# Optimization experiments

Hardware: AMD Instinct MI355X
Metric: run time of the kernel (lower is better)

Reference implementation:

```python
import math
import jax, jax.numpy as jnp
from jax import lax

D_MODEL = 1024
BATCH = 4
SEQ = 8192
DEPTH = 4

CTX_LEN = 256
GRID_W = 64
N_EVEN = (DEPTH + 1) // 2
N_ODD = DEPTH // 2
EPS = 1e-6
N_MOD = 6
D_FF = 4 * D_MODEL
C_HYENA = D_MODEL // 2
HYENA_ORDER = 2
HYENA_SHORT_W = 3
N_BANDS = 16
FILTER_EMB = 1 + 2 * N_BANDS
FILTER_HIDDEN = 64
DECAY_MIN = math.log(100.0) / 1.5
DECAY_MAX = math.log(100.0) / 0.3
DIFF_HEAD_DIM = 64
DIFF_V_DIM = 2 * DIFF_HEAD_DIM
DIFF_HEADS = (D_MODEL // 2) // DIFF_V_DIM
C_DIFF = DIFF_HEADS * DIFF_V_DIM
QK_WIDTH = DIFF_HEADS * 2 * DIFF_HEAD_DIM
HY_WIDTH = 3 * C_HYENA
D_EVEN_IN = HY_WIDTH + 2 * QK_WIDTH + C_DIFF
EVEN_SPLITS = (HY_WIDTH, HY_WIDTH + QK_WIDTH, HY_WIDTH + 2 * QK_WIDTH)
KV_START = HY_WIDTH + QK_WIDTH
ROPE_AXIS = DIFF_HEAD_DIM // 2
ROPE_BASE = 10000.0
Q_BLOCK = 128
D_RNN = 1280
RG_BLOCKS = 16
RG_BS = D_RNN // RG_BLOCKS
RG_CONV_W = 4
RG_CONV_LEFT = 2
RG_C = 8.0


def rms_norm(x, g):
    xf = x.astype(jnp.float32)
    y = xf * lax.rsqrt(jnp.mean(xf * xf, axis=-1, keepdims=True) + EPS)
    return (y * g.astype(jnp.float32)).astype(x.dtype)


def modulate(x, g, shift, scale):
    return rms_norm(x, g) * (1.0 + scale) + shift


def ada_mod(cond, w, b, n):
    m = jax.nn.silu(cond) @ w[:, :n * D_MODEL] + b[:n * D_MODEL]
    return jnp.split(m, n, axis=-1)


def dw_conv(x, w, b, left):
    width, L = w.shape[0], x.shape[1]
    xp = jnp.pad(x, ((0, 0), (left, width - 1 - left), (0, 0)))
    return sum(w[j] * xp[:, j:j + L] for j in range(width)) + b


def sq_relu_mlp(x, w1, w2):
    return jnp.square(jax.nn.relu(x @ w1)) @ w2


def hyena_filters(L, w1, b1, w2, b2, w3, b3, freq, decay):
    t = jnp.arange(L, dtype=jnp.float32) / L
    bands = jnp.arange(1, N_BANDS + 1, dtype=jnp.float32)
    ang = 2.0 * math.pi * t[:, None] * bands
    feats = jnp.concatenate([t[:, None], jnp.cos(ang), jnp.sin(ang)], axis=-1)
    h = jnp.sin(freq * (feats @ w1 + b1))
    h = jnp.sin(freq * (h @ w2 + b2))
    h = (h @ w3 + b3).reshape(L, HYENA_ORDER, 2, C_HYENA)
    h = h * jnp.exp(-t[:, None, None, None] * jnp.abs(decay))
    hf, hb = h[:, :, 0], h[:, :, 1]
    return jnp.concatenate([hf, jnp.zeros_like(hf[:1]), hb[:0:-1]], axis=0)


def fft_long_conv(u, k_hat, bias):
    L = u.shape[1]
    U = jnp.fft.rfft(u.astype(jnp.float32), n=2 * L, axis=1)
    y = jnp.fft.irfft(U * k_hat, n=2 * L, axis=1)[:, :L]
    return (y + u * bias).astype(u.dtype)


def hyena_mix(u3, short_w, short_b, hy_bias, fparams):
    L = u3.shape[1]
    u3 = dw_conv(u3, short_w, short_b, 1)
    v, x1, x2 = jnp.split(u3, 3, axis=-1)
    k_hat = jnp.fft.rfft(hyena_filters(L, *fparams), axis=0)
    z = x1 * fft_long_conv(v, k_hat[:, 0], hy_bias[0])
    z = x2 * fft_long_conv(z, k_hat[:, 1], hy_bias[1])
    return z


def axial_rope(x, rows, cols):
    freqs = ROPE_BASE ** (-jnp.arange(0, ROPE_AXIS, 2, dtype=jnp.float32) / ROPE_AXIS)

    def rot(xa, pos):
        ang = pos[:, None] * freqs
        cos = jnp.cos(ang)[:, None, None, :]
        sin = jnp.sin(ang)[:, None, None, :]
        a1, a2 = jnp.split(xa, 2, axis=-1)
        return jnp.concatenate([a1 * cos - a2 * sin, a2 * cos + a1 * sin], axis=-1)

    out = jnp.concatenate([rot(x[..., :ROPE_AXIS], rows), rot(x[..., ROPE_AXIS:], cols)], axis=-1)
    return out.astype(x.dtype)


def diff_attend(q, k, v, lam):
    s = jnp.einsum('bqhjd,bkhjd->bhjqk', q, k).astype(jnp.float32) * (DIFF_HEAD_DIM ** -0.5)
    p = jax.nn.softmax(s, axis=-1)
    a = p[:, :, 0] - lam * p[:, :, 1]
    return jnp.einsum('bhqk,bkhe->bqhe', a.astype(v.dtype), v)


def diff_heads_out(o, subln_g, lam_init):
    B, L = o.shape[:2]
    return (rms_norm(o, subln_g) * (1.0 - lam_init)).reshape(B, L, C_DIFF)


def even_mixer(h_ctx, h_lat, rows, cols, w_in, w_out, short_w, short_b,
               f_w1, f_b1, f_w2, f_b2, f_w3, f_b3, f_freq, f_decay, hy_bias,
               lq1, lk1, lq2, lk2, subln_g, lam_init, ctx_out):
    B, L, _ = h_lat.shape
    Lc = h_ctx.shape[1]
    fparams = (f_w1, f_b1, f_w2, f_b2, f_w3, f_b3, f_freq, f_decay)
    lam = jnp.exp(jnp.sum(lq1 * lk1)) - jnp.exp(jnp.sum(lq2 * lk2)) + lam_init
    qk_shape = (DIFF_HEADS, 2, DIFF_HEAD_DIM)
    u_lat, q_lat, k_lat, v_lat = jnp.split(h_lat @ w_in, EVEN_SPLITS, axis=-1)
    q_lat = axial_rope(q_lat.reshape(B, L, *qk_shape), rows, cols)
    k_lat = axial_rope(k_lat.reshape(B, L, *qk_shape), rows, cols)
    v_lat = v_lat.reshape(B, L, DIFF_HEADS, DIFF_V_DIM)
    if ctx_out:
        u_ctx, q_ctx, k_ctx, v_ctx = jnp.split(h_ctx @ w_in, EVEN_SPLITS, axis=-1)
        q_ctx = q_ctx.reshape(B, Lc, *qk_shape)
    else:
        k_ctx, v_ctx = jnp.split(h_ctx @ w_in[:, KV_START:], 2, axis=-1)
    k_ctx = k_ctx.reshape(B, Lc, *qk_shape)
    v_ctx = v_ctx.reshape(B, Lc, DIFF_HEADS, DIFF_V_DIM)
    k_all = jnp.concatenate([k_lat, k_ctx], axis=1)
    v_all = jnp.concatenate([v_lat, v_ctx], axis=1)
    n_blk = L // Q_BLOCK
    q_blocks = jnp.moveaxis(q_lat.reshape(B, n_blk, Q_BLOCK, *qk_shape), 1, 0)
    o_lat = lax.map(lambda qb: diff_attend(qb, k_all, v_all, lam), q_blocks)
    o_lat = jnp.moveaxis(o_lat, 0, 1).reshape(B, L, DIFF_HEADS, DIFF_V_DIM)
    y_lat = jnp.concatenate([hyena_mix(u_lat, short_w, short_b, hy_bias, fparams),
                             diff_heads_out(o_lat, subln_g, lam_init)], axis=-1) @ w_out
    if not ctx_out:
        return None, y_lat
    o_ctx = diff_attend(q_ctx, k_ctx, v_ctx, lam)
    y_ctx = jnp.concatenate([hyena_mix(u_ctx, short_w, short_b, hy_bias, fparams),
                             diff_heads_out(o_ctx, subln_g, lam_init)], axis=-1) @ w_out
    return y_ctx, y_lat


def rglru_gates(xc, wa, ba, wx, bx, lam):
    B, L, _ = xc.shape
    xb = xc.reshape(B, L, RG_BLOCKS, RG_BS)
    r = jax.nn.sigmoid(jnp.einsum('blnc,ncd->blnd', xb, wa).reshape(B, L, D_RNN) + ba)
    i = jax.nn.sigmoid(jnp.einsum('blnc,ncd->blnd', xb, wx).reshape(B, L, D_RNN) + bx)
    log_a = -RG_C * r.astype(jnp.float32) * jax.nn.softplus(-lam.astype(jnp.float32))
    a = jnp.exp(log_a)
    b = jnp.sqrt(-jnp.expm1(2.0 * log_a)) * (i * xc).astype(jnp.float32)
    return a, b


def _combine(left, right):
    return (left[0] * right[0], right[0] * left[1] + right[1])


def linear_scan(a, b, h0):
    A, Bc = lax.associative_scan(_combine, (a, b), axis=1)
    return Bc if h0 is None else Bc + A * h0[:, None, :]


def odd_mixer(h_ctx, h_lat, w_in, w_out, conv_w, conv_b, wa, ba, wx, bx, lam, ctx_out):
    g_lat, x_lat = jnp.split(h_lat @ w_in, 2, axis=-1)
    if ctx_out:
        g_ctx, x_ctx = jnp.split(h_ctx @ w_in, 2, axis=-1)
    else:
        x_ctx = h_ctx @ w_in[:, D_RNN:]
    x_ctx = dw_conv(x_ctx, conv_w, conv_b, RG_CONV_LEFT)
    x_lat = dw_conv(x_lat, conv_w, conv_b, RG_CONV_LEFT)
    h_lat_dirs, h_ctx_dirs = [], []
    for d in range(2):
        flip = (lambda t: jnp.flip(t, axis=1)) if d == 1 else (lambda t: t)
        a_c, b_c = rglru_gates(flip(x_ctx), wa[d], ba[d], wx[d], bx[d], lam[d])
        h_c = linear_scan(a_c, b_c, None)
        a_l, b_l = rglru_gates(flip(x_lat), wa[d], ba[d], wx[d], bx[d], lam[d])
        h_lat_dirs.append(flip(linear_scan(a_l, b_l, h_c[:, -1])))
        if ctx_out:
            h_ctx_dirs.append(flip(h_c))
    y_lat = ((h_lat_dirs[0] + h_lat_dirs[1]).astype(g_lat.dtype) * jax.nn.gelu(g_lat)) @ w_out
    if not ctx_out:
        return None, y_lat
    y_ctx = ((h_ctx_dirs[0] + h_ctx_dirs[1]).astype(g_ctx.dtype) * jax.nn.gelu(g_ctx)) @ w_out
    return y_ctx, y_lat


def setup_inputs(seed: int = 0) -> dict:
    key = jax.random.key(seed)
    ks = iter(jax.random.split(key, 48))

    def nrm(shape, scale):
        return scale * jax.random.normal(next(ks), shape, jnp.float32)

    D = D_MODEL
    decay0 = jnp.linspace(DECAY_MIN, DECAY_MAX, C_HYENA, dtype=jnp.float32)
    a0 = jax.random.uniform(next(ks), (N_ODD, 2, D_RNN), jnp.float32, 0.9, 0.999)
    s0 = a0 ** (1.0 / RG_C)
    rg_lam = jnp.log(s0) - jnp.log1p(-s0)
    return {
        'x': nrm((BATCH, SEQ, D), 1.0),
        'c': nrm((BATCH, D), 1.0),
        'ctx': nrm((BATCH, CTX_LEN, D), 1.0),
        'c_ctx': nrm((D,), 1.0),
        'ada_w': nrm((DEPTH, D, N_MOD * D), 0.5 * D ** -0.5),
        'ada_b': nrm((DEPTH, N_MOD * D), 0.02),
        'norm1_g': 1.0 + nrm((DEPTH, D), 0.02),
        'norm2_g': 1.0 + nrm((DEPTH, D), 0.02),
        'mlp_w1': nrm((DEPTH, D, D_FF), D ** -0.5),
        'mlp_w2': nrm((DEPTH, D_FF, D), D_FF ** -0.5),
        'final_g': 1.0 + nrm((D,), 0.02),
        'ev_w_in': nrm((N_EVEN, D, D_EVEN_IN), D ** -0.5),
        'ev_w_out': nrm((N_EVEN, C_HYENA + C_DIFF, D), (C_HYENA + C_DIFF) ** -0.5),
        'hy_short_w': nrm((N_EVEN, HYENA_SHORT_W, HY_WIDTH), HYENA_SHORT_W ** -0.5),
        'hy_short_b': nrm((N_EVEN, HY_WIDTH), 0.02),
        'hy_f_w1': nrm((N_EVEN, FILTER_EMB, FILTER_HIDDEN), FILTER_EMB ** -0.5),
        'hy_f_b1': nrm((N_EVEN, FILTER_HIDDEN), 0.02),
        'hy_f_w2': nrm((N_EVEN, FILTER_HIDDEN, FILTER_HIDDEN), FILTER_HIDDEN ** -0.5),
        'hy_f_b2': nrm((N_EVEN, FILTER_HIDDEN), 0.02),
        'hy_f_w3': nrm((N_EVEN, FILTER_HIDDEN, HYENA_ORDER * 2 * C_HYENA), 0.05 * FILTER_HIDDEN ** -0.5),
        'hy_f_b3': nrm((N_EVEN, HYENA_ORDER * 2 * C_HYENA), 0.005),
        'hy_f_freq': 1.0 + nrm((N_EVEN, FILTER_HIDDEN), 0.1),
        'hy_f_decay': decay0 + nrm((N_EVEN, HYENA_ORDER, 2, C_HYENA), 0.1),
        'hy_bias': nrm((N_EVEN, HYENA_ORDER, C_HYENA), 1.0),
        'df_lq1': nrm((N_EVEN, DIFF_HEAD_DIM), 0.1),
        'df_lk1': nrm((N_EVEN, DIFF_HEAD_DIM), 0.1),
        'df_lq2': nrm((N_EVEN, DIFF_HEAD_DIM), 0.1),
# ... rest of the reference not shown
```

## Files before the change

### kernel.hip

```cpp
#include <hip/hip_runtime.h>
#include <hip/hip_cooperative_groups.h>
#include <cstdio>
#include <cstdint>
namespace cg = cooperative_groups;
namespace pg8 {
#define PG8_LAS __attribute__((address_space(3)))
typedef unsigned short bf16_t;
typedef short bf16x8 __attribute__((ext_vector_type(8)));
typedef float f32x4 __attribute__((ext_vector_type(4)));
typedef unsigned u32x4 __attribute__((ext_vector_type(4)));
constexpr int BM = 256, BK = 64, HALF = 128, HTB = HALF * BK * 2  , STAGE_BYTES = 8 * HTB, NXCD = 8, WGM = 8;

__host__ __device__ __forceinline__ int lds_byte(int r, int c) { const int st = (r >> 4) * 2 + (c >> 5), rr = r & 15, cc = c & 31, ob = rr * 64 + cc * 2; return st * 1024 + (ob ^ (((ob >> 9) & 1) << 5)); }
__host__ __device__ __forceinline__ void stage_rc(int b, int& R, int& C) { const int st = b / 1024, sb = b % 1024, swz = sb ^ (((sb >> 9) & 1) << 5); R = (st >> 1) * 16 + swz / 64; C = (st & 1) * 32 + (swz % 64) / 2; }
__host__ __device__ __forceinline__ int perm32(int rho) { const int n = rho >> 4, i = rho & 15; return 8 * (i >> 2) + 4 * n + (i & 3); }

struct Unit { int pm, pn; };
struct Gemm { const bf16_t* A; const bf16_t* Bt; int M, N, K; };

struct StaticOrder {
    int nM, nN, nwg, G, c;
    __host__ __device__ void init(int M, int N, int G_, int c_) { nM = M / BM; nN = N / BM; nwg = nM * nN; G = G_; c = c_; }
    __host__ __device__ bool next(int i, Unit& u) const {
        const long L = (long)i * G + c; if (L >= nwg) return false;
// ... 457 lines not shown

__device__ __forceinline__ void p0_phase(KArgsR a, LAS unsigned char* lds, int tid, int lane, int wid) {
    const int G = gridDim.x, bid = blockIdx.x;
    const int gw = bid * 8 + wid, ngw = G * 8;
    {
        LAS float* sl = (LAS float*)(lds + 69632);
        LAS float* red = (LAS float*)(lds + 90112);
        const float* c = a.in[1]; const float* cctx = a.in[3]; const float* ada_w = a.in[4]; const float* ada_b = a.in[5];
        float* MODS = (float*)(a.ws + WS_MODS);
        for (int idx = tid; idx < 5 * 1024; idx += NTHR) { const int s = idx >> 10, k = idx & 1023; const float x = s < 4 ? c[s * 1024 + k] : cctx[k]; sl[idx] = x / (1.0f + __expf(-x)); }
        __syncthreads();
        for (int item = bid; item < 384; item += G) {
            const int i = item / 96, cgp = item % 96;
            const float* W = ada_w + (size_t)i * 1024 * 6144 + cgp * 64 + lane;
            float acc[5] = {0.f, 0.f, 0.f, 0.f, 0.f};
            const int k0 = wid * 128;
#pragma unroll 8
            for (int kk = 0; kk < 128; ++kk) {
                const float w = W[(size_t)(k0 + kk) * 6144];
#pragma unroll
                for (int s = 0; s < 5; ++s) acc[s] += sl[s * 1024 + k0 + kk] * w;
            }
#pragma unroll
            for (int s = 0; s < 5; ++s) red[(wid * 5 + s) * 64 + lane] = acc[s];
            __syncthreads();
            if (tid < 320) {
                const int s = tid >> 6, l = tid & 63; float sum = ada_b[i * 6144 + cgp * 64 + l];
#pragma unroll
                for (int w = 0; w < 8; ++w) sum += red[(w * 5 + s) * 64 + l];
                MODS[(size_t)(i * 5 + s) * 6144 + cgp * 64 + l] = sum;
            }
            __syncthreads();
        }
    }
    {
        LAS float* scr = (LAS float*)(lds + wid * 8448);
        bf16_t* WB = (bf16_t*)(a.ws + WS_WB);
        for (int mi = 0; mi < 16; ++mi) {
            const float* W; int K, N; bf16_t* WT;
            if (mi < 4)       { W = a.in[8]  + (size_t)mi * 1024 * 4096;        K = 1024; N = 4096; WT = WB + WB_W1 + (size_t)mi * 4096 * 1024; }
            else if (mi < 8)  { W = a.in[9]  + (size_t)(mi - 4) * 4096 * 1024;  K = 4096; N = 1024; WT = WB + WB_W2 + (size_t)(mi - 4) * 4096 * 1024; }
            else if (mi < 10) { W = a.in[11] + (size_t)(mi - 8) * 1024 * 3072;  K = 1024; N = 3072; WT = WB + WB_EVIN + (size_t)(mi - 8) * 3072 * 1024; }
            else if (mi < 12) { W = a.in[12] + (size_t)(mi - 10) * 1024 * 1024; K = 1024; N = 1024; WT = WB + WB_EVOUT + (size_t)(mi - 10) * 1024 * 1024; }
            else if (mi < 14) { W = a.in[29] + (size_t)(mi - 12) * 1024 * 2560; K = 1024; N = 2560; WT = WB + WB_ODIN + (size_t)(mi - 12) * 2560 * 1024; }
            else              { W = a.in[30] + (size_t)(mi - 14) * 1280 * 1024; K = 1280; N = 1024; WT = WB + WB_ODOUT + (size_t)(mi - 14) * 1024 * 1280; }
            const int nit = (K / 64) * (N / 32);
            for (int it = gw; it < nit; it += ngw) transpose_item(W, K, N, WT, scr, it, lane);
        }
    }
    {
        bf16_t* WSC = (bf16_t*)(a.ws + WS_WSC);
        for (int it = bid; it < 128; it += G) {
            const int mat = it & 1, jdn = it >> 1;
            const float* W = (mat ? a.in[35] : a.in[33]) + (size_t)jdn * 6400;
            bf16_t* O = WSC + (size_t)it * 7680;
            for (int idx = tid; idx < 7680; idx += NTHR) { const int dp = idx / 96, c = idx % 96; O[idx] = (bf16_t)f2bf(c < 80 ? W[c * 80 + dp] : 0.f); }
        }
    }
    {
        _Float16* H2 = (_Float16*)(a.ws + WS_H2);
        for (int rowi = gw; rowi < 2 * 8448; rowi += ngw) {
            const int j = rowi / 8448, p = rowi % 8448;
            const float* w1 = a.in[15] + j * 33 * 64; const float* b1 = a.in[16] + j * 64; const float* w2 = a.in[17] + j * 64 * 64; const float* b2 = a.in[18] + j * 64;
            const float fq = a.in[21][j * 64 + lane];
            int pp, L; if (p < 8192) { pp = p; L = 8192; } else { pp = p - 8192; L = 256; }
            const float invL = 1.0f / (float)L;
            const float t = (float)pp * invL;
            float z = b1[lane] + t * w1[lane];
#pragma unroll 4
            for (int n = 1; n <= 16; ++n) {
                const float rv = (float)((pp * n) & (L - 1)) * invL;
                z += cos_rev(rv) * w1[n * 64 + lane] + sin_rev(rv) * w1[(16 + n) * 64 + lane];
            }
            const float h1 = fsin(fq * z);
            float z2 = b2[lane];
#pragma unroll 8
            for (int k = 0; k < 64; ++k) z2 += __builtin_bit_cast(float, __builtin_amdgcn_readlane(__builtin_bit_cast(int, h1), k)) * w2[k * 64 + lane];
            H2[(size_t)rowi * 64 + lane] = (_Float16)fsin(fq * z2);
        }
    }
}

__device__ __forceinline__ cf2 cmul(cf2 a, cf2 b) { return MKCF(a.x * b.x - a.y * b.y, a.x * b.y + a.y * b.x); }
__device__ __forceinline__ void fft_fwd(LAS cf2* X, int tid) {
#pragma unroll 1
    for (int s = 0; s < 7; ++s) {
        const int lq = 12 - 2 * s, q = 1 << lq;
        const float rs = __builtin_bit_cast(float, (unsigned)(127 - (lq + 2)) << 23);
        if (lq > 9) {
#pragma unroll 2
            for (int i = 0; i < 8; ++i) {
                const int bf = tid + NTHR * i, j = bf & (q - 1), i0 = ((bf >> lq) << (lq + 2)) + j;
                const cf2 x0 = X[i0], x1 = X[i0 + q], x2 = X[i0 + 2 * q], x3 = X[i0 + 3 * q];
                const float rv = (float)j * rs;
                const cf2 w1 = MKCF(cos_rev(rv), -sin_rev(rv)), w2 = cmul(w1, w1), w3 = cmul(w2, w1);
                const cf2 A = MKCF(x0.x + x2.x, x0.y + x2.y), B = MKCF(x0.x - x2.x, x0.y - x2.y), C = MKCF(x1.x + x3.x, x1.y + x3.y), D = MKCF(x1.x - x3.x, x1.y - x3.y);
                X[i0] = MKCF(A.x + C.x, A.y + C.y);
                X[i0 + q] = cmul(MKCF(B.x + D.y, B.y - D.x), w1);
                X[i0 + 2 * q] = cmul(MKCF(A.x - C.x, A.y - C.y), w2);
                X[i0 + 3 * q] = cmul(MKCF(B.x - D.y, B.y + D.x), w3);
            }
        } else {
            const int j = tid & (q - 1);
            const float rv = (float)j * rs;
            const cf2 w1 = MKCF(cos_rev(rv), -sin_rev(rv)), w2 = cmul(w1, w1), w3 = cmul(w2, w1);
#pragma unroll 4
            for (int i = 0; i < 8; ++i) {
                const int bf = tid + NTHR * i, i0 = ((bf >> lq) << (lq + 2)) + j;
                const cf2 x0 = X[i0], x1 = X[i0 + q], x2 = X[i0 + 2 * q], x3 = X[i0 + 3 * q];
                const cf2 A = MKCF(x0.x + x2.x, x0.y + x2.y), B = MKCF(x0.x - x2.x, x0.y - x2.y), C = MKCF(x1.x + x3.x, x1.y + x3.y), D = MKCF(x1.x - x3.x, x1.y - x3.y);
                X[i0] = MKCF(A.x + C.x, A.y + C.y);
                X[i0 + q] = cmul(MKCF(B.x + D.y, B.y - D.x), w1);
                X[i0 + 2 * q] = cmul(MKCF(A.x - C.x, A.y - C.y), w2);
                X[i0 + 3 * q] = cmul(MKCF(B.x - D.y, B.y + D.x), w3);
            }
        }
        __syncthreads();
    }
}
__device__ __forceinline__ void fft_inv(LAS cf2* X, int tid) {
#pragma unroll 1
    for (int s = 6; s >= 0; --s) {
        const int lq = 12 - 2 * s, q = 1 << lq;
        const float rs = __builtin_bit_cast(float, (unsigned)(127 - (lq + 2)) << 23);
        if (lq > 9) {
#pragma unroll 2
            for (int i = 0; i < 8; ++i) {
                const int bf = tid + NTHR * i, j = bf & (q - 1), i0 = ((bf >> lq) << (lq + 2)) + j;
                const float rv = (float)j * rs;
                const cf2 w1 = MKCF(cos_rev(rv), sin_rev(rv)), w2 = cmul(w1, w1), w3 = cmul(w2, w1);
                const cf2 u0 = X[i0], u1 = cmul(X[i0 + q], w1), u2 = cmul(X[i0 + 2 * q], w2), u3 = cmul(X[i0 + 3 * q], w3);
                const cf2 A = MKCF(u0.x + u2.x, u0.y + u2.y), B = MKCF(u0.x - u2.x, u0.y - u2.y), C = MKCF(u1.x + u3.x, u1.y + u3.y), D = MKCF(u1.x - u3.x, u1.y - u3.y);
                X[i0] = MKCF(A.x + C.x, A.y + C.y);
                X[i0 + q] = MKCF(B.x - D.y, B.y + D.x);
                X[i0 + 2 * q] = MKCF(A.x - C.x, A.y - C.y);
                X[i0 + 3 * q] = MKCF(B.x + D.y, B.y - D.x);
            }
        } else {
            const int j = tid & (q - 1);
            const float rv = (float)j * rs;
            const cf2 w1 = MKCF(cos_rev(rv), sin_rev(rv)), w2 = cmul(w1, w1), w3 = cmul(w2, w1);
#pragma unroll 4
            for (int i = 0; i < 8; ++i) {
                const int bf = tid + NTHR * i, i0 = ((bf >> lq) << (lq + 2)) + j;
                const cf2 u0 = X[i0], u1 = cmul(X[i0 + q], w1), u2 = cmul(X[i0 + 2 * q], w2), u3 = cmul(X[i0 + 3 * q], w3);
                const cf2 A = MKCF(u0.x + u2.x, u0.y + u2.y), B = MKCF(u0.x - u2.x, u0.y - u2.y), C = MKCF(u1.x + u3.x, u1.y + u3.y), D = MKCF(u1.x - u3.x, u1.y - u3.y);
                X[i0] = MKCF(A.x + C.x, A.y + C.y);
                X[i0 + q] = MKCF(B.x - D.y, B.y + D.x);
                X[i0 + 2 * q] = MKCF(A.x - C.x, A.y - C.y);
                X[i0 + 3 * q] = MKCF(B.x + D.y, B.y - D.x);
            }
        }
        __syncthreads();
    }
}
__device__ __forceinline__ void mul_spectrum(LAS cf2* X, const unsigned* KH, float bias, int tid) {
#pragma unroll 4
    for (int i = 0; i < 32; ++i) {
        const int p = tid + NTHR * i;
        const h16x2 kh = __builtin_bit_cast(h16x2, KH[p]);
        X[p] = cmul(X[p], MKCF((float)kh.x + bias, (float)kh.y));
    }
    __syncthreads();
}

typedef _Float16 f16x8 __attribute__((ext_vector_type(8)));
__device__ __forceinline__ int rev4_14(int x) { const unsigned r = __builtin_bitreverse32((unsigned)x) >> 18; return (int)(((r & 0x2AAAu) >> 1) | ((r & 0x1555u) << 1)); }
__device__ __forceinline__ void khat_item(KArgsR a, LAS unsigned char* lds, int j, int c, int tid) {
    LAS cf2* X = (LAS cf2*)lds; LAS float* Xf = (LAS float*)lds;
    const int lane = tid & 63, wid = tid >> 6, r = lane & 31, h = lane >> 5;
    const float* w3 = a.in[19] + (size_t)j * 64 * 2048; const float* b3 = a.in[20] + j * 2048; const float* decay = a.in[22] + (size_t)j * 2048;
    const _Float16* H2 = (const _Float16*)(a.ws + WS_H2) + (size_t)j * 8448 * 64;
    unsigned* KH = (unsigned*)(a.ws + WS_BIG + BIG_KH);
    const int o = (r >> 1) & 1, dir = r & 1;
    const int col = o * 1024 + dir * 512 + c;
    f16x8 bfr[4];
#pragma unroll
    for (int ks = 0; ks < 4; ++ks)
#pragma unroll
        for (int jj = 0; jj < 8; ++jj) bfr[ks][jj] = (r < 4) ? (_Float16)w3[(size_t)(16 * ks + 8 * h + jj) * 2048 + col] : (_Float16)0.f;
    const float bb = b3[col], dsc = fabsf(decay[col]) * (1.4426950408889634f / 8192.0f);
    if (tid == 0) X[8192] = MKCF(0.f, 0.f);
#pragma unroll 4
    for (int ti = 0; ti < 32; ++ti) {
        const int tl = wid + 8 * ti;
        f32x16 acc;
#pragma unroll
        for (int i = 0; i < 16; ++i) acc[i] = 0.f;
#pragma unroll
        for (int ks = 0; ks < 4; ++ks) {
            const f16x8 af = *(const f16x8*)(H2 + (size_t)(32 * tl + r) * 64 + 16 * ks + 8 * h);
            acc = __builtin_amdgcn_mfma_f32_32x32x16_f16(af, bfr[ks], acc, 0, 0, 0);
        }
        if (r < 4) {
#pragma unroll
            for (int i = 0; i < 16; ++i) {
                const int p = 32 * tl + (i & 3) + 8 * (i >> 2) + 4 * h;
                const float val = (acc[i] + bb) * __builtin_amdgcn_exp2f(-(float)p * dsc);
                if (dir == 0) Xf[2 * p + o] = val;
                else if (p != 0) Xf[2 * (16384 - p) + o] = val;
            }
        }
    }
    __syncthreads();
    fft_fwd(X, tid);
#pragma unroll 4
    for (int i = 0; i < 32; ++i) {
        const int p = tid + NTHR * i;
        const int k = rev4_14(p), pm = rev4_14((16384 - k) & 16383);
        const cf2 z = X[p], zm = X[pm];
        h16x2 k0, k1;
        k0.x = (_Float16)(0.5f * (z.x + zm.x)); k0.y = (_Float16)(0.5f * (z.y - zm.y));
        k1.x = (_Float16)(0.5f * (z.y + zm.y)); k1.y = (_Float16)(0.5f * (zm.x - z.x));
        KH[(size_t)c * 16384 + p] = __builtin_bit_cast(unsigned, k0);
        KH[(size_t)(512 + c) * 16384 + p] = __builtin_bit_cast(unsigned, k1);
    }
    __syncthreads();
}

__device__ __forceinline__ float conv3_at(const bf16_t* p, int t, float w0, float w1, float w2, float bs) {
    const float l = t > 0 ? bf2f(p[t - 1]) : 0.f, m = bf2f(p[t]), r = t < 8191 ? bf2f(p[t + 1]) : 0.f;
    return w0 * l + w1 * m + w2 * r + bs;
}
__device__ __forceinline__ void conv3_pair(const bf16_t* p, int t2, float w0, float w1, float w2, float bs, float (&o)[2]) {
    const unsigned wm = *(const unsigned*)(p + t2);
    const unsigned wl = t2 > 0 ? *(const unsigned*)(p + t2 - 2) : 0u, wr = t2 < 8190 ? *(const unsigned*)(p + t2 + 2) : 0u;
    const float xm1 = __builtin_bit_cast(float, wl & 0xffff0000u), x0 = __builtin_bit_cast(float, wm << 16), x1 = __builtin_bit_cast(float, wm & 0xffff0000u), x2 = __builtin_bit_cast(float, wr << 16);
    o[0] = w0 * xm1 + w1 * x0 + w2 * x1 + bs; o[1] = w0 * x0 + w1 * x1 + w2 * x2 + bs;
}
__device__ __forceinline__ void hyena_lat_item(KArgsR a, LAS unsigned char* lds, int j, int c, int pair, int tid) {
    LAS cf2* X = (LAS cf2*)lds;
    const bf16_t* UT = (const bf16_t*)(a.ws + WS_BIG + BIG_U);
    const unsigned* KH = (const unsigned*)(a.ws + WS_BIG + BIG_KH);
    bf16_t* ACT = (bf16_t*)(a.ws + WS_ACT);
    const float* sw = a.in[13] + (size_t)j * 3 * 1536; const float* sb = a.in[14] + j * 1536; const float* hbias = a.in[23] + j * 1024;
    const int b0 = 2 * pair;
    const bf16_t* V0 = UT + ((size_t)b0 * 1536 + c) * 8192; const bf16_t* V1 = V0 + (size_t)1536 * 8192;
    const float wv0 = sw[c], wv1 = sw[1536 + c], wv2 = sw[3072 + c], bv = sb[c];
    const float wa0 = sw[512 + c], wa1 = sw[1536 + 512 + c], wa2 = sw[3072 + 512 + c], ba_ = sb[512 + c];
    const float wb0 = sw[1024 + c], wb1 = sw[1536 + 1024 + c], wb2 = sw[3072 + 1024 + c], bb_ = sb[1024 + c];
    const float bias0 = hbias[c], bias1 = hbias[512 + c];
#pragma unroll 4
    for (int i = 0; i < 8; ++i) {
        const int t2 = 2 * tid + 1024 * i;
        const unsigned w0 = *(const unsigned*)(V0 + t2), w1 = *(const unsigned*)(V1 + t2);
        f32x4 o; o.x = __builtin_bit_cast(float, w0 << 16); o.y = __builtin_bit_cast(float, w1 << 16); o.z = __builtin_bit_cast(float, w0 & 0xffff0000u); o.w = __builtin_bit_cast(float, w1 & 0xffff0000u);
        *(LAS f32x4*)(X + t2) = o;
    }
    __syncthreads();
#pragma unroll 2
    for (int i = 0; i < 16; ++i) {
        const int t = tid + NTHR * i;
        const cf2 l = t > 0 ? X[t - 1] : MKCF(0.f, 0.f), m = X[t], r = t < 8191 ? X[t + 1] : MKCF(0.f, 0.f);
        X[8192 + t] = MKCF(wv0 * l.x + wv1 * m.x + wv2 * r.x + bv, wv0 * l.y + wv1 * m.y + wv2 * r.y + bv);
    }
    __syncthreads();
#pragma unroll 2
    for (int i = 0; i < 16; ++i) { const int t = tid + NTHR * i; X[t] = X[8192 + t]; X[8192 + t] = MKCF(0.f, 0.f); }
    __syncthreads();
    fft_fwd(X, tid);
    mul_spectrum(X, KH + (size_t)c * 16384, bias0, tid);
    fft_inv(X, tid);
    {
        const bf16_t* A0 = V0 + (size_t)512 * 8192; const bf16_t* A1 = V1 + (size_t)512 * 8192;
#pragma unroll 2
        for (int i = 0; i < 8; ++i) {
            const int t2 = 2 * tid + 1024 * i;
            float xa[2], xb[2];
            conv3_pair(A0, t2, wa0, wa1, wa2, ba_, xa); conv3_pair(A1, t2, wa0, wa1, wa2, ba_, xb);
            const f32x4 y = *(const LAS f32x4*)(X + t2);
            f32x4 o; o.x = xa[0] * y.x * (1.0f / 16384.0f); o.y = xb[0] * y.y * (1.0f / 16384.0f); o.z = xa[1] * y.z * (1.0f / 16384.0f); o.w = xb[1] * y.w * (1.0f / 16384.0f);
            *(LAS f32x4*)(X + t2) = o; *(LAS f32x4*)(X + 8192 + t2) = (f32x4){0.f, 0.f, 0.f, 0.f};
        }
    }
    __syncthreads();
    fft_fwd(X, tid);
    mul_spectrum(X, KH + (size_t)(512 + c) * 16384, bias1, tid);
    fft_inv(X, tid);
    {
        const bf16_t* B0 = V0 + (size_t)1024 * 8192; const bf16_t* B1 = V1 + (size_t)1024 * 8192;
#pragma unroll 2
        for (int i = 0; i < 8; ++i) {
            const int t2 = 2 * tid + 1024 * i;
            float xa[2], xb[2];
            conv3_pair(B0, t2, wb0, wb1, wb2, bb_, xa); conv3_pair(B1, t2, wb0, wb1, wb2, bb_, xb);
            const f32x4 y = *(const LAS f32x4*)(X + t2);
            ACT[(size_t)(b0 * 8192 + t2) * 1024 + c] = (bf16_t)f2bf(xa[0] * y.x * (1.0f / 16384.0f));
            ACT[(size_t)((b0 + 1) * 8192 + t2) * 1024 + c] = (bf16_t)f2bf(xb[0] * y.y * (1.0f / 16384.0f));
            ACT[(size_t)(b0 * 8192 + t2 + 1) * 1024 + c] = (bf16_t)f2bf(xa[1] * y.z * (1.0f / 16384.0f));
            ACT[(size_t)((b0 + 1) * 8192 + t2 + 1) * 1024 + c] = (bf16_t)f2bf(xb[1] * y.w * (1.0f / 16384.0f));
        }
    }
    __syncthreads();
}

__device__ __forceinline__ void hyena_ctx_item(KArgsR a, LAS unsigned char* lds, int j, int c, int tid) {
    LAS float* ks = (LAS float*)lds;
    LAS float* vc = ks + 1024;
    LAS float* zc = vc + 1024;
    LAS float* w3c = zc + 1024;
    const bf16_t* U = (const bf16_t*)(a.ws + WS_BIG + BIG_U);
    bf16_t* ACT = (bf16_t*)(a.ws + WS_ACT);
    const float* w3 = a.in[19] + (size_t)j * 64 * 2048; const float* b3 = a.in[20] + j * 2048; const float* decay = a.in[22] + (size_t)j * 2048;
    const _Float16* H2 = (const _Float16*)(a.ws + WS_H2) + ((size_t)j * 8448 + 8192) * 64;
    const float* sw = a.in[13] + (size_t)j * 3 * 1536; const float* sb = a.in[14] + j * 1536; const float* hbias = a.in[23] + j * 1024;
    if (tid < 256) w3c[tid] = w3[(size_t)(tid & 63) * 2048 + (tid >> 6) * 512 + c];
    if (tid < 2) ks[tid * 512] = 0.f;
    __syncthreads();
    float x1c[2], x2c[2];
#pragma unroll
    for (int k = 0; k < 2; ++k) {
        const int idx = tid + NTHR * k;
        {
            const int od = idx >> 8, p = idx & 255, col = od * 512 + c, o = od >> 1, dir = od & 1;
            const f16x8* hr = (const f16x8*)(H2 + (size_t)p * 64); float dot = 0.f;
#pragma unroll
            for (int u8 = 0; u8 < 8; ++u8) { const f16x8 hv = hr[u8];
#pragma unroll
                for (int e = 0; e < 8; ++e) dot += (float)hv[e] * w3c[od * 64 + u8 * 8 + e]; }
            const float val = (dot + b3[col]) * __expf(-(float)p * (1.0f / 256.0f) * fabsf(decay[col]));
            if (dir == 0) ks[o * 512 + 256 + p] = val; else if (p != 0) ks[o * 512 + 256 - p] = val;
        }
        {
            const int b = idx >> 8, t = idx & 255;
            float cv[3];
#pragma unroll
            for (int g = 0; g < 3; ++g) {
                const int ch = g * 512 + c;
                const bf16_t* Ur = U + (size_t)4 * 1536 * 8192 + ((size_t)b * 1536 + ch) * 256 + t;
                const float l = t > 0 ? bf2f(Ur[-1]) : 0.f, m = bf2f(Ur[0]), r = t < 255 ? bf2f(Ur[1]) : 0.f;
                cv[g] = sw[ch] * l + sw[1536 + ch] * m + sw[3072 + ch] * r + sb[ch];
            }
            vc[idx] = cv[0]; x1c[k] = cv[1]; x2c[k] = cv[2];
        }
    }
    __syncthreads();
    const float bias0 = hbias[c], bias1 = hbias[512 + c];
#pragma unroll
    for (int k = 0; k < 2; ++k) {
        const int idx = tid + NTHR * k, b = idx >> 8, t = idx & 255;
        float y = 0.f;
        const LAS float* kp = ks + 256 + t; const LAS f32x4* vp = (const LAS f32x4*)(vc + b * 256);
#pragma unroll 4
        for (int s4 = 0; s4 < 64; ++s4) { const f32x4 v = vp[s4]; y += kp[-4 * s4] * v.x + kp[-4 * s4 - 1] * v.y + kp[-4 * s4 - 2] * v.z + kp[-4 * s4 - 3] * v.w; }
        zc[idx] = x1c[k] * (y + vc[idx] * bias0);
    }
    __syncthreads();
#pragma unroll
    for (int k = 0; k < 2; ++k) {
        const int idx = tid + NTHR * k, b = idx >> 8, t = idx & 255;
        float y = 0.f;
        const LAS float* kp = ks + 512 + 256 + t; const LAS f32x4* vp = (const LAS f32x4*)(zc + b * 256);
#pragma unroll 4
        for (int s4 = 0; s4 < 64; ++s4) { const f32x4 v = vp[s4]; y += kp[-4 * s4] * v.x + kp[-4 * s4 - 1] * v.y + kp[-4 * s4 - 2] * v.z + kp[-4 * s4 - 3] * v.w; }
        ACT[(size_t)(ML + b * 256 + t) * 1024 + c] = (bf16_t)f2bf(x2c[k] * (y + zc[idx] * bias1));
    }
    __syncthreads();
}

#define MFMA32(a_, b_, c_) __builtin_amdgcn_mfma_f32_32x32x16_bf16((a_), (b_), (c_), 0, 0, 0)
#define MFMA16(a_, b_, c_) __builtin_amdgcn_mfma_f32_16x16x32_bf16((a_), (b_), (c_), 0, 0, 0)
// ... 279 lines not shown
#define EN(k) (ONLY_KIND < 0 || ONLY_KIND == (k))
#ifdef PROBE_SUB
#define PROBE_SUBV PROBE_SUB
#else
#define PROBE_SUBV 0
#endif
#ifndef MK_MULTI
#define MK_MULTI 0
#endif
__global__ void __launch_bounds__(NTHR, 2) mega_fwd(KArgs a_by_value) {
    extern __shared__ __attribute__((aligned(16))) unsigned char lds_raw[];
    LAS unsigned char* lds = (LAS unsigned char*)lds_raw;
    cg::grid_group grid = cg::this_grid();
    const int tid0 = threadIdx.x;
    if (tid0 < 2) ((LAS unsigned*)(lds + LDS_BARST))[tid0] = 0u;
    __syncthreads();
    (void)xcd_barrier_post((unsigned*)(a_by_value.ws + WS_BAR), (volatile LAS unsigned*)(lds + LDS_BARST));
    const int G = gridDim.x, bid0 = blockIdx.x, ngw = G * 8;
    const int ph_lo = a_by_value.ph_lo, ph_hi = a_by_value.ph_hi;
#pragma unroll 1
#ifdef PROBE_KIND
    for (int pp = 2 * ph_lo; pp < 2 * ph_hi; ++pp) {
        const int ph = pp >> 1;
#else
    for (int ph = ph_lo; ph < ph_hi; ++ph) {
#endif
        const KArgsP ap = opaque_kargs((KArgsP)__builtin_amdgcn_kernarg_segment_ptr());

        KArgsR a = *ap;
#define KOPQ int tid = tid0; asm volatile("" : "+v"(tid)); const int lane = tid & 63, wid = __builtin_amdgcn_readfirstlane(tid >> 6); int bid = bid0; asm volatile("" : "+s"(bid)); bid = __builtin_amdgcn_readfirstlane(bid); (void)lane; int gw = bid * 8 + wid; asm volatile("" : "+v"(gw)); gw = __builtin_amdgcn_readfirstlane(gw); (void)gw; int i = iL; asm volatile("" : "+s"(i)); i = __builtin_amdgcn_readfirstlane(i); const int j = i >> 1; const bool even = (i & 1) == 0; const int Mrows = (i == 3) ? ML : MT; (void)j; (void)even; (void)Mrows; const KArgsP apb_ = opaque_kargs(ap); KArgsR a = *apb_; unsigned char* ws = a.ws; bf16_t* ACT = (bf16_t*)(ws + WS_ACT); bf16_t* BIG = (bf16_t*)(ws + WS_BIG); bf16_t* WB = (bf16_t*)(ws + WS_WB); bf16_t* HCTX = (bf16_t*)(ws + WS_HCTX); float* MODS = (float*)(ws + WS_MODS); bf16_t* H = (bf16_t*)((unsigned char*)a.out + 64 * MiB); const float* mods_i = MODS + (size_t)i * 5 * 6144; const float* srcLat = (i == 0) ? a.in[0] : nullptr; const float* srcCtx = (i == 0) ? a.in[2] : nullptr; (void)ACT; (void)BIG; (void)WB; (void)HCTX; (void)mods_i; (void)srcLat; (void)srcCtx; (void)H;
        int kind, iL = 0, sub = 0;
        if (ph == 0) kind = 0;
        else if (ph >= NPHASE - 2) { kind = 9; sub = ph - (NPHASE - 2); }
        else {
            const int q = ph - 1, st = q % 7; iL = q / 7;
            const bool ev = (iL & 1) == 0;
            kind = st == 0 ? 1 : st == 1 ? (ev ? 2 : 3) : st == 2 ? (ev ? 4 : 5) : st == 3 ? 7 : st == 4 ? 1 : st == 5 ? 3 : 7;
            sub = (st >= 4) ? 1 : 0;
        }
#ifdef PROBE_KIND
        if ((pp & 1) && kind != PROBE_KIND) continue;
#endif
        if (kind == 0 && EN(0)) { KOPQ
            p0_phase(a, lds, tid, lane, wid);
        } else if (kind == 1 && EN(1)) { KOPQ
            if (sub == 0) {
                norm_rows(srcLat, srcCtx, H, HCTX, a.in[6] + i * 1024, mods_i, 0, 1024, ACT, MT, gw, ngw, lane);
                if (even) { for (int it = bid; it < 512; it += G) khat_item(a, lds, j, it, tid); }
            } else {
                norm_rows(nullptr, nullptr, H, HCTX, a.in[7] + i * 1024, mods_i, 3072, 4096, ACT, Mrows, gw, ngw, lane);
            }
        } else if (kind == 2 && EN(2)) { KOPQ
            pg8::Gemm g{ACT, WB + WB_EVIN + (size_t)j * 3072 * 1024, MT, 3072, 1024}; pg8::StaticOrder S; S.init(MT, 3072, G, bid);
            EpiEvenIn E{(bf16_t*)(ws + WS_BIG + BIG_U), (bf16_t*)(ws + WS_BIG + BIG_Q), (bf16_t*)(ws + WS_BIG + BIG_K), (bf16_t*)(ws + WS_BIG + BIG_VT)};
            pg8::gemm_phase<EpiEvenIn, pg8::StaticOrder, true, true>(lds, g, S, E);
        } else if (kind == 3 && EN(3)) { KOPQ
            const int N = sub ? 4096 : 2560;
            const bf16_t* Bt = sub ? WB + WB_W1 + (size_t)i * 4096 * 1024 : WB + WB_ODIN + (size_t)j * 2560 * 1024;
            const int Mg = sub ? Mrows : MT;
            pg8::Gemm g{ACT, Bt, Mg, N, 1024}; pg8::StaticOrder S; S.init(Mg, N, G, bid);
            EpiStore E{BIG, N, sub};
            pg8::gemm_phase<EpiStore, pg8::StaticOrder, true, true>(lds, g, S, E);
        } else if (kind == 4 && EN(4)) { KOPQ
            const float s1 = wave_sum(a.in[24][j * 64 + lane] * a.in[25][j * 64 + lane], lane), s2 = wave_sum(a.in[26][j * 64 + lane] * a.in[27][j * 64 + lane], lane);
            const float lam_init = 0.8f - 0.6f * __expf(-0.3f * (float)i);
            const float lam = __expf(s1) - __expf(s2) + lam_init;
            const float* subg = a.in[28] + j * 128;
#ifdef PROBE_SUB
            const bool rep_ = (pp & 1);
#else
            const bool rep_ = false;
#endif
            if (!rep_ || PROBE_SUBV == 0)
            {
                const int vcu = (G % 8 == 0) ? (bid % 8) * (G / 8) + bid / 8 : bid;
                for (int it = vcu; it < 528; it += G) {
                    int b, hh, qrow0, ktlo;
                    if (it < 512) { b = it >> 7; hh = (it >> 5) & 3; qrow0 = b * 8192 + (it & 31) * 256; ktlo = 0; }
                    else { const int u = it - 512; b = u >> 2; hh = u & 3; qrow0 = ML + b * 256; ktlo = 128; }
                    attn_unit(a, lds, b, hh, qrow0, ktlo, 132, lam, 1.0f - lam_init, subg, tid);
                }
            }
            if (!rep_ || PROBE_SUBV == 1)
            {
                const bool xm = (G == 256);
                for (int it = bid; it < 1024; it += G) {
                    int c, pair;
                    if (xm) { const int rnd = it >> 8, xcd = bid & 7, slot = bid >> 3; c = rnd * 128 + xcd * 16 + (slot >> 1); pair = slot & 1; }
                    else { c = it >> 1; pair = it & 1; }
                    hyena_lat_item(a, lds, j, c, pair, tid);
                }
            }
            if (!rep_ || PROBE_SUBV == 2)
            for (int it = bid; it < 512; it += G) hyena_ctx_item(a, lds, j, it, tid);
        } else if (kind == 5 && EN(5)) { KOPQ
            for (int cid = bid; cid < 256; cid += G) scan_chain(a, lds, j, cid, tid);
        } else if (kind == 7 && EN(7)) { KOPQ
            const int K = sub ? 4096 : (even ? 1024 : 1280);
            const bf16_t* A = sub ? BIG : ACT;
            const bf16_t* Bt = sub ? WB + WB_W2 + (size_t)i * 4096 * 1024 : (even ? WB + WB_EVOUT + (size_t)j * 1024 * 1024 : WB + WB_ODOUT + (size_t)j * 1024 * 1280);
            pg8::Gemm g{A, Bt, Mrows, 1024, K}; pg8::StaticOrder S; S.init(Mrows, 1024, G, bid);
            EpiResid E{sub ? nullptr : srcLat, sub ? nullptr : srcCtx, H, HCTX, mods_i, sub ? 5120 : 2048};
            pg8::gemm_phase<EpiResid, pg8::StaticOrder, true, true>(lds, g, S, E);
        } else { KOPQ
            if (sub == 0) final_norm(H, a.out, (float*)(ws + WS_ACT), a.in[10], gw, ngw, lane);
            else final_copy((const float*)(ws + WS_ACT), a.out + (size_t)16384 * 1024, bid * NTHR + tid, G * NTHR);
        }
        #ifdef PROBE_SYNCS
        if (ph == 0) { for (int e = 0; e < PROBE_SYNCS; ++e) grid.sync(); }
#endif
#ifdef PROBE_KIND
        if (pp + 1 < 2 * ph_hi) grid.sync();
#else
        if (ph + 1 < ph_hi) { if (ph_hi > 4096) grid.sync(); else { XcdBarrier xb_; xb_.bar = (unsigned*)(ap->ws + WS_BAR); xb_.x = xb_xcc_id(); xb_.st = (volatile LAS unsigned*)(lds + LDS_BARST); xcd_barrier(xb_); } }
#endif
    }
}

extern "C" void kernel_launch(void* const* d_in, const int* in_sizes, int n_in, void* d_out, int out_size, void* d_ws, size_t ws_size, hipStream_t stream) {
    static int grid = 0;
    if (grid == 0) {
        if (n_in != 38 || in_sizes[0] != ML * DM || out_size != ML * DM || ws_size < WS_END) {
            fprintf(stderr, "kernel_launch: unexpected shapes: n_in %d in0 %d out %d ws %zu (need %zu)\n", n_in, n_in > 0 ? in_sizes[0] : -1, out_size, ws_size, (size_t)WS_END); grid = -1; return; }
        int dev = 0, cus = 0, per_cu = 0;
        (void)hipGetDevice(&dev); (void)hipDeviceGetAttribute(&cus, hipDeviceAttributeMultiprocessorCount, dev);
        if (hipFuncSetAttribute((const void*)mega_fwd, hipFuncAttributeMaxDynamicSharedMemorySize, LDS_BYTES) != hipSuccess) { fprintf(stderr, "kernel_launch: hipFuncSetAttribute failed\n"); grid = -1; return; }
        if (hipOccupancyMaxActiveBlocksPerMultiprocessor(&per_cu, (const void*)mega_fwd, NTHR, LDS_BYTES) != hipSuccess || per_cu < 1) { fprintf(stderr, "kernel_launch: occupancy query says %d\n", per_cu); per_cu = 1; }
        (void)hipGetLastError();
        grid = cus * 1;
        if (grid <= 0) grid = 256;
    }
    if (grid < 0) return;
    if (hipMemsetAsync((char*)d_ws + WS_BAR, 0, 16384, stream) != hipSuccess) { fprintf(stderr, "kernel_launch: memset of the barrier words failed\n"); return; }
    KArgs a{};
    for (int k = 0; k < 38; ++k) a.in[k] = (const float*)d_in[k];
    a.out = (float*)d_out; a.ws = (unsigned char*)d_ws;
#if MK_MULTI
    for (int p = 0; p < NPHASE; ++p) { a.ph_lo = p; a.ph_hi = p + 1; hipLaunchKernelGGL(mega_fwd, dim3(grid), dim3(NTHR), LDS_BYTES, stream, a); }
#else
    a.ph_lo = 0; a.ph_hi = NPHASE;
    void* args[] = {&a};
    hipError_t e = hipLaunchCooperativeKernel((const void*)mega_fwd, dim3(grid), dim3(NTHR), args, LDS_BYTES, stream);
    if (e != hipSuccess) fprintf(stderr, "kernel_launch: cooperative launch failed: %s (grid %d)\n", hipGetErrorString(e), grid);
#endif
}
```

Measured before the change: 8.747 ms.

## Exploit zero-padded input and discarded half in Hyena FFT convolutions

Adds templated forward/inverse FFT variants. The forward variant treats the upper half of the zero-padded input as zero in its first radix-4 stage, and the inverse variant skips writing the upper-half outputs in its last stage because they are never read. This removes the explicit zero-fill of the padding region and some LDS reads and writes per FFT in the latent Hyena item. It also drops the XCD-aware channel remapping for the Hyena latent loop in favour of a simple strided assignment, which may change L2 locality.

```diff
diff --git a/kernel.hip b/kernel.hip
--- a/kernel.hip
+++ b/kernel.hip
@@ -563,7 +563,7 @@
 }
 
 __device__ __forceinline__ cf2 cmul(cf2 a, cf2 b) { return MKCF(a.x * b.x - a.y * b.y, a.x * b.y + a.y * b.x); }
-__device__ __forceinline__ void fft_fwd(LAS cf2* X, int tid) {
+template <bool UZ> __device__ __forceinline__ void fft_fwd_t(LAS cf2* X, int tid) {
 #pragma unroll 1
     for (int s = 0; s < 7; ++s) {
         const int lq = 12 - 2 * s, q = 1 << lq;
@@ -572,7 +572,8 @@
 #pragma unroll 2
             for (int i = 0; i < 8; ++i) {
                 const int bf = tid + NTHR * i, j = bf & (q - 1), i0 = ((bf >> lq) << (lq + 2)) + j;
-                const cf2 x0 = X[i0], x1 = X[i0 + q], x2 = X[i0 + 2 * q], x3 = X[i0 + 3 * q];
+                const bool z = UZ && (s == 0);
+                const cf2 x0 = X[i0], x1 = X[i0 + q], x2 = z ? MKCF(0.f, 0.f) : X[i0 + 2 * q], x3 = z ? MKCF(0.f, 0.f) : X[i0 + 3 * q];
                 const float rv = (float)j * rs;
                 const cf2 w1 = MKCF(cos_rev(rv), -sin_rev(rv)), w2 = cmul(w1, w1), w3 = cmul(w2, w1);
                 const cf2 A = MKCF(x0.x + x2.x, x0.y + x2.y), B = MKCF(x0.x - x2.x, x0.y - x2.y), C = MKCF(x1.x + x3.x, x1.y + x3.y), D = MKCF(x1.x - x3.x, x1.y - x3.y);
@@ -599,7 +600,8 @@
         __syncthreads();
     }
 }
-__device__ __forceinline__ void fft_inv(LAS cf2* X, int tid) {
+__device__ __forceinline__ void fft_fwd(LAS cf2* X, int tid) { fft_fwd_t<false>(X, tid); }
+template <bool LH> __device__ __forceinline__ void fft_inv_t(LAS cf2* X, int tid) {
 #pragma unroll 1
     for (int s = 6; s >= 0; --s) {
         const int lq = 12 - 2 * s, q = 1 << lq;
@@ -614,8 +616,10 @@
                 const cf2 A = MKCF(u0.x + u2.x, u0.y + u2.y), B = MKCF(u0.x - u2.x, u0.y - u2.y), C = MKCF(u1.x + u3.x, u1.y + u3.y), D = MKCF(u1.x - u3.x, u1.y - u3.y);
                 X[i0] = MKCF(A.x + C.x, A.y + C.y);
                 X[i0 + q] = MKCF(B.x - D.y, B.y + D.x);
-                X[i0 + 2 * q] = MKCF(A.x - C.x, A.y - C.y);
-                X[i0 + 3 * q] = MKCF(B.x + D.y, B.y - D.x);
+                if (!(LH && s == 0)) {
+                    X[i0 + 2 * q] = MKCF(A.x - C.x, A.y - C.y);
+                    X[i0 + 3 * q] = MKCF(B.x + D.y, B.y - D.x);
+                }
             }
         } else {
             const int j = tid & (q - 1);
@@ -635,6 +639,7 @@
         __syncthreads();
     }
 }
+__device__ __forceinline__ void fft_inv(LAS cf2* X, int tid) { fft_inv_t<false>(X, tid); }
 __device__ __forceinline__ void mul_spectrum(LAS cf2* X, const unsigned* KH, float bias, int tid) {
 #pragma unroll 4
     for (int i = 0; i < 32; ++i) {
@@ -737,11 +742,11 @@
     }
     __syncthreads();
 #pragma unroll 2
-    for (int i = 0; i < 16; ++i) { const int t = tid + NTHR * i; X[t] = X[8192 + t]; X[8192 + t] = MKCF(0.f, 0.f); }
-    __syncthreads();
-    fft_fwd(X, tid);
+    for (int i = 0; i < 16; ++i) { const int t = tid + NTHR * i; X[t] = X[8192 + t]; }
+    __syncthreads();
+    fft_fwd_t<true>(X, tid);
     mul_spectrum(X, KH + (size_t)c * 16384, bias0, tid);
-    fft_inv(X, tid);
+    fft_inv_t<true>(X, tid);
     {
         const bf16_t* A0 = V0 + (size_t)512 * 8192; const bf16_t* A1 = V1 + (size_t)512 * 8192;
 #pragma unroll 2
@@ -751,13 +756,13 @@
             conv3_pair(A0, t2, wa0, wa1, wa2, ba_, xa); conv3_pair(A1, t2, wa0, wa1, wa2, ba_, xb);
             const f32x4 y = *(const LAS f32x4*)(X + t2);
             f32x4 o; o.x = xa[0] * y.x * (1.0f / 16384.0f); o.y = xb[0] * y.y * (1.0f / 16384.0f); o.z = xa[1] * y.z * (1.0f / 16384.0f); o.w = xb[1] * y.w * (1.0f / 16384.0f);
-            *(LAS f32x4*)(X + t2) = o; *(LAS f32x4*)(X + 8192 + t2) = (f32x4){0.f, 0.f, 0.f, 0.f};
-        }
-    }
-    __syncthreads();
-    fft_fwd(X, tid);
+            *(LAS f32x4*)(X + t2) = o;
+        }
+    }
+    __syncthreads();
+    fft_fwd_t<true>(X, tid);
     mul_spectrum(X, KH + (size_t)(512 + c) * 16384, bias1, tid);
-    fft_inv(X, tid);
+    fft_inv_t<true>(X, tid);
     {
         const bf16_t* B0 = V0 + (size_t)1024 * 8192; const bf16_t* B1 = V1 + (size_t)1024 * 8192;
 #pragma unroll 2
@@ -1203,15 +1208,7 @@
                 }
             }
             if (!rep_ || PROBE_SUBV == 1)
-            {
-                const bool xm = (G == 256);
-                for (int it = bid; it < 1024; it += G) {
-                    int c, pair;
-                    if (xm) { const int rnd = it >> 8, xcd = bid & 7, slot = bid >> 3; c = rnd * 128 + xcd * 16 + (slot >> 1); pair = slot & 1; }
-                    else { c = it >> 1; pair = it & 1; }
-                    hyena_lat_item(a, lds, j, c, pair, tid);
-                }
-            }
+            for (int it = bid; it < 1024; it += G) hyena_lat_item(a, lds, j, it >> 1, it & 1, tid);
             if (!rep_ || PROBE_SUBV == 2)
             for (int it = bid; it < 512; it += G) hyena_ctx_item(a, lds, j, it, tid);
         } else if (kind == 5 && EN(5)) { KOPQ
```

New measurement: 8.716 ms. No clear change (-0.4%).
